# Performance work log

Hardware: AMD Instinct MI355X
Metric: run time of the kernel (lower is better)

Reference implementation:

```python
"""Hybrid autoregressive decoder trunk of DEPTH layers (Hymba-style parallel head groups).

Each layer, with adaLN shift/scale/gate taken from a per-sequence conditioning vector c:
  x += 1/2 * g1 * SwiGLU(mod1(RMSNorm(x)))                       # macaron half-step FFN
  x += g2 * W_out [ DiffAttn heads | S5 SSM groups ](mod2(RMSNorm(x)))  # parallel head groups
  x += 1/2 * g3 * SwiGLU(mod3(RMSNorm(x)))                       # macaron half-step FFN
The attention and SSM head groups read one combined input projection, and their outputs are
concatenated into one output projection. Differential attention uses QK-norm and a T5
relative-position bias table shared by all layers. Everything is causal.
Inputs: x (BATCH, SEQ, D_MODEL) float32, c (BATCH, D_MODEL) float32, plus parameters.
Output: (BATCH, SEQ, D_MODEL).
"""
import math
import jax, jax.numpy as jnp
from jax import lax

D_MODEL = 2048
BATCH = 1
SEQ = 8192
DEPTH = 2

MIX_WIDTH = D_MODEL
ATT_WIDTH = MIX_WIDTH // 2
SSM_WIDTH = MIX_WIDTH - ATT_WIDTH
DIFF_HEAD_DIM = 64
V_HEAD_DIM = 2 * DIFF_HEAD_DIM
N_ATT_HEADS = ATT_WIDTH // V_HEAD_DIM
SSM_GROUP = 16
N_SSM_GROUPS = SSM_WIDTH // SSM_GROUP
SSM_STATE = 64
IN_WIDTH = 3 * ATT_WIDTH + SSM_WIDTH
D_FF = 256 * ((8 * D_MODEL // 3 + 255) // 256)
N_BUCKETS = 32
MAX_DISTANCE = 128
Q_BLOCK = 128
N_COND = 9
NORM_EPS = 1e-6
SUBLN_EPS = 1e-5
NEG_INF = -1e30


def rms_norm(x, g, eps=NORM_EPS):
    xf = x.astype(jnp.float32)
    y = xf * lax.rsqrt(jnp.mean(xf * xf, axis=-1, keepdims=True) + eps)
    return (y * g.astype(jnp.float32)).astype(x.dtype)


def modulate(h, shift, scale):
    return h * (1.0 + scale[:, None, :]) + shift[:, None, :]


def swiglu(h, w_gate, w_up, w_down):
    return (jax.nn.silu(h @ w_gate) * (h @ w_up)) @ w_down


def t5_causal_buckets(dist):
    max_exact = N_BUCKETS // 2
    d = jnp.maximum(dist, 1).astype(jnp.float32)
    large = max_exact + (jnp.log(d / max_exact) / math.log(MAX_DISTANCE / max_exact)
                         * (N_BUCKETS - max_exact)).astype(jnp.int32)
    large = jnp.minimum(large, N_BUCKETS - 1)
    return jnp.where(dist < max_exact, dist, large)


def diff_attention(q, k, v, bias_dist, lam):
    b, L = q.shape[0], q.shape[1]
    nb = L // Q_BLOCK
    scale = DIFF_HEAD_DIM ** -0.5
    k_pos = jnp.arange(L)
    q_blocks = q.reshape(b, nb, Q_BLOCK, N_ATT_HEADS, 2, DIFF_HEAD_DIM).transpose(1, 0, 2, 3, 4, 5)

    def one_block(args):
        q_blk, idx = args
        q_pos = idx * Q_BLOCK + jnp.arange(Q_BLOCK)
        dist = q_pos[:, None] - k_pos[None, :]
        s = jnp.einsum('bqhme,bkhme->bhmqk', q_blk, k).astype(jnp.float32) * scale
        bias = bias_dist[jnp.clip(dist, 0, L - 1)].transpose(2, 0, 1)
        s = jnp.where(dist >= 0, s + bias[None, :, None], NEG_INF)
        p = jax.nn.softmax(s, axis=-1)
        a = p[:, :, 0] - lam * p[:, :, 1]
        return jnp.einsum('bhqk,bkhd->bqhd', a.astype(v.dtype), v)

    o = lax.map(one_block, (q_blocks, jnp.arange(nb)))
    return o.transpose(1, 0, 2, 3, 4).reshape(b, L, N_ATT_HEADS, V_HEAD_DIM)


def ssm_combine(e1, e2):
    a1, b1 = e1
    a2, b2 = e2
    return a1 * a2, a2 * b1 + b2


def s5_ssm(u, lam_re, lam_im, log_step, b_re, b_im, c_re, c_im, d):
    f32 = jnp.float32
    uf = u.astype(f32)
    lam = lax.complex(jnp.minimum(lam_re.astype(f32), -1e-4), lam_im.astype(f32))
    step = jnp.exp(log_step.astype(f32))[:, None]
    lam_bar = jnp.exp(lam * step)
    b_bar = ((lam_bar - 1.0) / lam)[:, :, None] * lax.complex(b_re.astype(f32), b_im.astype(f32))
    bu = jnp.einsum('blgh,gph->blgp', uf.astype(jnp.complex64), b_bar)
    a = jnp.broadcast_to(lam_bar, bu.shape)
    _, states = lax.associative_scan(ssm_combine, (a, bu), axis=1)
    cm = lax.complex(c_re.astype(f32), c_im.astype(f32))
    y = jnp.einsum('blgp,ghp->blgh', states, cm).real + d.astype(f32) * uf
    return y.astype(u.dtype)


def hybrid_mixer(h, bias_dist, layer_idx, w_in, w_out, q_norm_g, k_norm_g,
                 lq1, lk1, lq2, lk2, subln_g,
                 lam_re, lam_im, log_step, b_re, b_im, c_re, c_im, d, glu_w, glu_b):
    b, L = h.shape[0], h.shape[1]
    proj = h @ w_in
    q, k, v, u = jnp.split(proj, [ATT_WIDTH, 2 * ATT_WIDTH, 3 * ATT_WIDTH], axis=-1)
    q = rms_norm(q.reshape(b, L, N_ATT_HEADS, 2, DIFF_HEAD_DIM), q_norm_g)
    k = rms_norm(k.reshape(b, L, N_ATT_HEADS, 2, DIFF_HEAD_DIM), k_norm_g)
    v = v.reshape(b, L, N_ATT_HEADS, V_HEAD_DIM)
    lam_init = 0.8 - 0.6 * math.exp(-0.3 * layer_idx)
    f32 = jnp.float32
    lam = (jnp.exp(jnp.sum(lq1.astype(f32) * lk1.astype(f32)))
           - jnp.exp(jnp.sum(lq2.astype(f32) * lk2.astype(f32))) + lam_init)
    att = diff_attention(q, k, v, bias_dist, lam)
    att = (rms_norm(att, subln_g, SUBLN_EPS) * (1.0 - lam_init)).reshape(b, L, ATT_WIDTH)
    y = s5_ssm(u.reshape(b, L, N_SSM_GROUPS, SSM_GROUP), lam_re, lam_im, log_step,
               b_re, b_im, c_re, c_im, d)
    y = jax.nn.gelu(y.reshape(b, L, SSM_WIDTH))
    y = y * jax.nn.sigmoid(y @ glu_w + glu_b)
    return jnp.concatenate([att, y], axis=-1) @ w_out


def setup_inputs(seed: int = 0) -> dict:
    key = jax.random.key(seed)
    ks = jax.random.split(key, 32)
    f32 = jnp.float32

    def nrm(k, shape, scale):
        return jax.random.normal(k, shape, f32) * scale

    P, G, Hc = SSM_STATE, N_SSM_GROUPS, SSM_GROUP
    lam_im0 = math.pi * jnp.arange(P, dtype=f32)
    return {
        'x': nrm(ks[0], (BATCH, SEQ, D_MODEL), 1.0),
        'c': nrm(ks[1], (BATCH, D_MODEL), 1.0),
        'rel_bias': nrm(ks[2], (N_BUCKETS, N_ATT_HEADS), 0.5),
        'ada_w': nrm(ks[3], (DEPTH, D_MODEL, N_COND * D_MODEL), D_MODEL ** -0.5),
        'ada_b': nrm(ks[4], (DEPTH, N_COND * D_MODEL), 0.02),
        'norm_g': 1.0 + nrm(ks[5], (DEPTH, 3, D_MODEL), 0.02),
        'ffn1_w_gate': nrm(ks[6], (DEPTH, D_MODEL, D_FF), D_MODEL ** -0.5),
        'ffn1_w_up': nrm(ks[7], (DEPTH, D_MODEL, D_FF), D_MODEL ** -0.5),
        'ffn1_w_down': nrm(ks[8], (DEPTH, D_FF, D_MODEL), D_FF ** -0.5),
        'ffn2_w_gate': nrm(ks[9], (DEPTH, D_MODEL, D_FF), D_MODEL ** -0.5),
        'ffn2_w_up': nrm(ks[10], (DEPTH, D_MODEL, D_FF), D_MODEL ** -0.5),
        'ffn2_w_down': nrm(ks[11], (DEPTH, D_FF, D_MODEL), D_FF ** -0.5),
        'w_in': nrm(ks[12], (DEPTH, D_MODEL, IN_WIDTH), D_MODEL ** -0.5),
        'w_out': nrm(ks[13], (DEPTH, MIX_WIDTH, D_MODEL), MIX_WIDTH ** -0.5),
        'q_norm_g': 1.0 + nrm(ks[14], (DEPTH, DIFF_HEAD_DIM), 0.02),
        'k_norm_g': 1.0 + nrm(ks[15], (DEPTH, DIFF_HEAD_DIM), 0.02),
        'lambda_q1': nrm(ks[16], (DEPTH, DIFF_HEAD_DIM), 0.1),
        'lambda_k1': nrm(ks[17], (DEPTH, DIFF_HEAD_DIM), 0.1),
        'lambda_q2': nrm(ks[18], (DEPTH, DIFF_HEAD_DIM), 0.1),
        'lambda_k2': nrm(ks[19], (DEPTH, DIFF_HEAD_DIM), 0.1),
        'subln_g': 1.0 + nrm(ks[20], (DEPTH, V_HEAD_DIM), 0.02),
        'ssm_lambda_re': -0.5 + nrm(ks[21], (DEPTH, G, P), 0.01),
        'ssm_lambda_im': lam_im0 + nrm(ks[22], (DEPTH, G, P), 0.01),
        'ssm_log_step': jax.random.uniform(ks[23], (DEPTH, G), f32,
                                           math.log(1e-3), math.log(1e-1)),
        'ssm_b_re': nrm(ks[24], (DEPTH, G, P, Hc), (2.0 * Hc) ** -0.5),
        'ssm_b_im': nrm(ks[25], (DEPTH, G, P, Hc), (2.0 * Hc) ** -0.5),
        'ssm_c_re': nrm(ks[26], (DEPTH, G, Hc, P), (2.0 * P) ** -0.5),
        'ssm_c_im': nrm(ks[27], (DEPTH, G, Hc, P), (2.0 * P) ** -0.5),
        'ssm_d': nrm(ks[28], (DEPTH, G, Hc), 1.0),
        'ssm_glu_w': nrm(ks[29], (DEPTH, SSM_WIDTH, SSM_WIDTH), SSM_WIDTH ** -0.5),
        'ssm_glu_b': nrm(ks[30], (DEPTH, SSM_WIDTH), 0.02),
    }


def reference(x, c, rel_bias, ada_w, ada_b, norm_g,
              ffn1_w_gate, ffn1_w_up, ffn1_w_down, ffn2_w_gate, ffn2_w_up, ffn2_w_down,
              w_in, w_out, q_norm_g, k_norm_g, lambda_q1, lambda_k1, lambda_q2, lambda_k2,
              subln_g, ssm_lambda_re, ssm_lambda_im, ssm_log_step,
              ssm_b_re, ssm_b_im, ssm_c_re, ssm_c_im, ssm_d, ssm_glu_w, ssm_glu_b):
    L = x.shape[1]
    bias_dist = rel_bias.astype(jnp.float32)[t5_causal_buckets(jnp.arange(L, dtype=jnp.int32))]
    cond = jax.nn.silu(c)
    for i in range(DEPTH):
        mod = cond @ ada_w[i] + ada_b[i]
        sh1, sc1, g1, sh2, sc2, g2, sh3, sc3, g3 = jnp.split(mod, N_COND, axis=-1)
        h = modulate(rms_norm(x, norm_g[i, 0]), sh1, sc1)
        x = x + 0.5 * g1[:, None, :] * swiglu(h, ffn1_w_gate[i], ffn1_w_up[i], ffn1_w_down[i])
        h = modulate(rms_norm(x, norm_g[i, 1]), sh2, sc2)
        m = hybrid_mixer(h, bias_dist, i, w_in[i], w_out[i], q_norm_g[i], k_norm_g[i],
                         lambda_q1[i], lambda_k1[i], lambda_q2[i], lambda_k2[i], subln_g[i],
                         ssm_lambda_re[i], ssm_lambda_im[i], ssm_log_step[i],
                         ssm_b_re[i], ssm_b_im[i], ssm_c_re[i], ssm_c_im[i], ssm_d[i],
                         ssm_glu_w[i], ssm_glu_b[i])
        x = x + g2[:, None, :] * m
        h = modulate(rms_norm(x, norm_g[i, 2]), sh3, sc3)
        x = x + 0.5 * g3[:, None, :] * swiglu(h, ffn2_w_gate[i], ffn2_w_up[i], ffn2_w_down[i])
    return x
```

## Files before the change

kernel.hip:

```cpp
#include <hip/hip_runtime.h>
#include <hip/hip_cooperative_groups.h>
#include <cstdio>
#include <cstdint>
namespace cg = cooperative_groups;
#ifndef MK_ONE_LAUNCH
#define MK_ONE_LAUNCH 1
#endif
namespace pg8 {
#define PG8_LAS __attribute__((address_space(3)))
typedef unsigned short bf16_t;
typedef short bf16x8 __attribute__((ext_vector_type(8)));
typedef float f32x4 __attribute__((ext_vector_type(4)));
typedef unsigned u32x4 __attribute__((ext_vector_type(4)));
constexpr int BM = 256, BK = 64, HALF = 128, HTB = HALF * BK * 2  , STAGE_BYTES = 8 * HTB, NXCD = 8, WGM = 8;

__host__ __device__ __forceinline__ int lds_byte(int r, int c) { const int st = (r >> 4) * 2 + (c >> 5), rr = r & 15, cc = c & 31, ob = rr * 64 + cc * 2; return st * 1024 + (ob ^ (((ob >> 9) & 1) << 5)); }
__host__ __device__ __forceinline__ void stage_rc(int b, int& R, int& C) { const int st = b / 1024, sb = b % 1024, swz = sb ^ (((sb >> 9) & 1) << 5); R = (st >> 1) * 16 + swz / 64; C = (st & 1) * 32 + (swz % 64) / 2; }
__host__ __device__ __forceinline__ int perm32(int rho) { const int n = rho >> 4, i = rho & 15; return 8 * (i >> 2) + 4 * n + (i & 3); }

struct Unit { int pm, pn; };
struct Gemm { const bf16_t* A; const bf16_t* Bt; int M, N, K; };

struct StaticOrder {
    int nM, nN, nwg, G, c;
// ... 363 lines not shown
  WAIT_BAR(3);
  qkt(pA0,pA1,Kbase,qr,negm,r32,hi);asm volatile("s_nop 15\n\ts_nop 7":"+v"(pA0),"+v"(pA1));CMASK(pA0,pA1,0);
  START(pA0,pA1);
  _Pragma("unroll") for(int r=0;r<16;++r)pA1[r]=__builtin_amdgcn_exp2f(pA1[r]);
  WAIT_BAR(0);
  DMA_K(3,0);DMA_V(1,SLOTB);
  ROT();
  kload8(kf,kp0+sl_cur);
  WAIT_BAR(2);
  s16x4 vlo[8],vhi[8]; u32x4 pw0,pw1,pw2,pw3;
  #define PKW(P,B) cvtpk_s(P[B],P[B+1])
  #define PAF(k) __builtin_bit_cast(bf16x8,pw##k)
  #define VFR(i) (bf16x8){vlo[i][0],vlo[i][1],vlo[i][2],vlo[i][3],vhi[i][0],vhi[i][1],vhi[i][2],vhi[i][3]}
  #define PIN(x) asm volatile("":"+v"(x))
  #define MX3(a,b,c) __builtin_fmaxf(__builtin_fmaxf((a),(b)),(c))
  #define GAPA(MF,A0,A1,A2,A3,W0,W1,PW) do{ MF; sacc+=A0; sacc+=A1; sacc+=A2; sacc+=A3; PIN(sacc); W0; W1; PIN(PW); SBAR(); }while(0)
  #define EX(v) __builtin_amdgcn_exp2f(v)
  #define GAPB(MF,X,B) do{ MF; X[B]=EX(X[B]); X[B+1]=EX(X[B+1]); X[B+2]=EX(X[B+2]); X[B+3]=EX(X[B+3]); PIN(X); SBAR(); }while(0)
  #define VRD(i) do{ vlo[i]=vtr(vp_+(((i)>>2)*4096+((i)&3)*1024)); vhi[i]=vtr(vp_+(((i)>>2)*4096+((i)&3)*1024+512)); }while(0)
  #define KRD(G,j) do{ if(G){ kload2(kf,kp0+sl_next,j); SBAR(); } }while(0)
  #define STEP(C0,C1,P0,P1,t,GK,GV,GL) do{ SBAR(); \
    const lds_cptr vp_=vp0+sl_prev; \
    VRD(0); SBAR(); float sacc=(P0[0]+P0[1]); \
    GAPA(C0=__builtin_amdgcn_mfma_f32_32x32x16_bf16(kf[0],qr[0],negm,0,0,0), P0[2],P0[3],P0[4],P0[5],     pw0[0]=PKW(P0,0), pw0[1]=PKW(P0,2), pw0); \
    VRD(4); SBAR(); GAPA(C1=__builtin_amdgcn_mfma_f32_32x32x16_bf16(kf[1],qr[0],negm,0,0,0), P0[6],P0[7],P0[8],P0[9],     pw0[2]=PKW(P0,4), pw0[3]=PKW(P0,6), pw0); \
    VRD(1); SBAR(); GAPA(C0=__builtin_amdgcn_mfma_f32_32x32x16_bf16(kf[2],qr[1],C0,0,0,0),   P0[10],P0[11],P0[12],P0[13], pw1[0]=PKW(P0,8), pw1[1]=PKW(P0,10), pw1); \
    VRD(5); SBAR(); GAPA(C1=__builtin_amdgcn_mfma_f32_32x32x16_bf16(kf[3],qr[1],C1,0,0,0),   P0[14],P0[15],P1[0],P1[1],   pw1[2]=PKW(P0,12),pw1[3]=PKW(P0,14), pw1); \
    VRD(2); SBAR(); GAPA(C0=__builtin_amdgcn_mfma_f32_32x32x16_bf16(kf[4],qr[2],C0,0,0,0),   P1[2],P1[3],P1[4],P1[5],     pw2[0]=PKW(P1,0), pw2[1]=PKW(P1,2), pw2); \
    VRD(6); SBAR(); GAPA(C1=__builtin_amdgcn_mfma_f32_32x32x16_bf16(kf[5],qr[2],C1,0,0,0),   P1[6],P1[7],P1[8],P1[9],     pw2[2]=PKW(P1,4), pw2[3]=PKW(P1,6), pw2); \
    VRD(3); SBAR(); GAPA(C0=__builtin_amdgcn_mfma_f32_32x32x16_bf16(kf[6],qr[3],C0,0,0,0),   P1[10],P1[11],P1[12],P1[13], pw3[0]=PKW(P1,8), pw3[1]=PKW(P1,10), pw3); \
    VRD(7); SBAR(); GAPA(C1=__builtin_amdgcn_mfma_f32_32x32x16_bf16(kf[7],qr[3],C1,0,0,0),   P1[14],P1[15],0.f,0.f,       pw3[2]=PKW(P1,12),pw3[3]=PKW(P1,14), pw3); \
    l_reg+=sacc; \
    if(GK){DMA_K((t)+3,sl_cur);} if(GV){DMA_V((t)+1,sl_next);} \
    CMASK(C0,C1,t); \
    { float a=MX3(C0[0],C0[1],C1[0]),b=MX3(C0[2],C0[3],C1[1]); a=MX3(a,C1[2],C1[3]); \
      _Pragma("unroll") for(int r=4;r<16;r+=4){a=MX3(a,C0[r],C0[r+1]);b=MX3(b,C0[r+2],C0[r+3]);a=MX3(a,C1[r],C1[r+1]);b=MX3(b,C1[r+2],C1[r+3]);} \
      float rm=__builtin_fmaxf(a,b); { auto rr=__builtin_amdgcn_permlane32_swap(__float_as_uint(rm),__float_as_uint(rm),false,false); rm=__builtin_fmaxf(__uint_as_float(rr[0]),__uint_as_float(rr[1])); } \
      resc=false; \
      if(__builtin_expect(__any(rm>(float)THRL),0)){ const float dl=__builtin_fmaxf(rm,0.f); mhat+=dl; \
        _Pragma("unroll") for(int r=0;r<16;++r){C0[r]-=dl;C1[r]-=dl;} \
        _Pragma("unroll") for(int r=0;r<16;++r)negm[r]=-mhat; asm volatile("":"+v"(negm)); \
        const float f=__builtin_amdgcn_exp2f(-dl); l_reg*=f; if(hi==0)wsf[r32]=f; resc=true; } } \
    SBAR(); \
    GAPB(o[0]=__builtin_amdgcn_mfma_f32_32x32x16_bf16(PAF(0),VFR(0),o[0],0,0,0), C0,0); \
    GAPB(o[1]=__builtin_amdgcn_mfma_f32_32x32x16_bf16(PAF(0),VFR(4),o[1],0,0,0), C0,4); \
    KRD(GL,0); GAPB(o[0]=__builtin_amdgcn_mfma_f32_32x32x16_bf16(PAF(1),VFR(1),o[0],0,0,0), C0,8); \
    KRD(GL,1); GAPB(o[1]=__builtin_amdgcn_mfma_f32_32x32x16_bf16(PAF(1),VFR(5),o[1],0,0,0), C0,12); \
    KRD(GL,2); GAPB(o[0]=__builtin_amdgcn_mfma_f32_32x32x16_bf16(PAF(2),VFR(2),o[0],0,0,0), C1,0); \
    KRD(GL,3); GAPB(o[1]=__builtin_amdgcn_mfma_f32_32x32x16_bf16(PAF(2),VFR(6),o[1],0,0,0), C1,4); \
    GAPB(o[0]=__builtin_amdgcn_mfma_f32_32x32x16_bf16(PAF(3),VFR(3),o[0],0,0,0), C1,8); \
    GAPB(o[1]=__builtin_amdgcn_mfma_f32_32x32x16_bf16(PAF(3),VFR(7),o[1],0,0,0), C1,12); \
    }while(0)
  int t=1;
  #undef CMASK
  #define CMASK(P0,P1,t) do{}while(0)
  for(;t+7<NT;t+=2){
    STEP(pB0,pB1,pA0,pA1,t,true,true,true);     WAIT_BAR(2); RESC(); ROT();
    STEP(pA0,pA1,pB0,pB1,t+1,true,true,true);   WAIT_BAR(2); RESC(); ROT();
  }
  #undef CMASK
  #define CMASK(P0,P1,t) do{int jb_=(t)-(NT-4); if(jb_>=-2)cmask(P0,P1,jb_,qrel,hi,btab);}while(0)
  #define ENDW(tt) do{ if((tt)+3<NT){WAIT_BAR(2);} else if((tt)+2<NT){WAIT_BAR(1);} else {WAIT_BAR(0);} }while(0)
  for(;t+1<NT;t+=2){
    STEP(pB0,pB1,pA0,pA1,t,(t+3<NT),(t+1<NT),(t+1<NT));       ENDW(t);   RESC(); ROT();
    STEP(pA0,pA1,pB0,pB1,t+1,(t+4<NT),(t+2<NT),(t+2<NT));     ENDW(t+1); RESC(); ROT();
  }
  STEP(pB0,pB1,pA0,pA1,NT-1,false,false,false); RESC();
  { float sacc=pB0[0]+pB0[1]; _Pragma("unroll") for(int r=2;r<16;++r)sacc+=pB0[r]; _Pragma("unroll") for(int r=0;r<16;++r)sacc+=pB1[r]; l_reg+=sacc;
    pw0=(u32x4){PKW(pB0,0),PKW(pB0,2),PKW(pB0,4),PKW(pB0,6)};pw1=(u32x4){PKW(pB0,8),PKW(pB0,10),PKW(pB0,12),PKW(pB0,14)};pw2=(u32x4){PKW(pB1,0),PKW(pB1,2),PKW(pB1,4),PKW(pB1,6)};pw3=(u32x4){PKW(pB1,8),PKW(pB1,10),PKW(pB1,12),PKW(pB1,14)};
    SBAR(); pv(o,vb0+sl_cur,PAF(0),PAF(1),PAF(2),PAF(3)); }
  #undef PKW
  #undef PAF
  #undef VFR
  #undef PIN
  #undef MX3
  #undef GAPA
  #undef GAPB
  #undef EX
  #undef VRD
  #undef KRD
  #undef STEP
  #undef ENDW
  {auto rr=__builtin_amdgcn_permlane32_swap(__float_as_uint(l_reg),__float_as_uint(l_reg),false,false);l_reg=__uint_as_float(rr[0])+__uint_as_float(rr[1]);}
  if(hi==0)wsf[32+r32]=l_reg;asm volatile("s_waitcnt lgkmcnt(0)":::"memory");
  float rli[16];
  #pragma unroll
  for(int r=0;r<16;++r)rli[r]=__builtin_amdgcn_rcpf(wsf[32+crow(r,hi)]);
  bf16*Ow=O+(rowbase+q0+wid*QBLK)*OPITCH+ocol;
  { bf16*stg=(bf16*)(shm+LDS_OST)+wid*2048;
    #pragma unroll
    for(int r=0;r<16;++r){const int orow=crow(r,hi);
      #pragma unroll
      for(int d0=0;d0<2;++d0)stg[orow*64+d0*32+r32]=__float2bfloat16(o[d0][r]*rli[r]);}
    asm volatile("s_waitcnt lgkmcnt(0)":::"memory");
    #pragma unroll
    for(int i=0;i<4;++i){const int row=i*8+(lane>>3),ch=lane&7; const u32x4 v=*(const u32x4*)(stg+row*64+ch*8); ATTN_STORE16(Ow+(long)row*OPITCH+ch*8,v);} }
  asm volatile("s_waitcnt lgkmcnt(0)\n\ts_barrier":::"memory");
  #undef DMA_K
  #undef DMA_V
  #undef CMASK
  #undef START
  #undef RESC
  #undef ROT
}
constexpr int ATTN_LDS_BYTES=LDS_BYTES;
struct AttnTensors { const bf16* Q; const bf16* K; const bf16* V; bf16* O; const float* biasd; };
template<int THRL=8> __device__ __forceinline__ void attn_phase(char*lds,const AttnTensors&T,int vcu){
  const int inst=vcu>>3, s=vcu&7;
  for(int i=0;i<4;++i){ const int qb=(i==0)?s:(i==1)?15-s:(i==2)?16+s:31-s;
    attn_unit<THRL>((inst>>1)*64,(inst>>2)*128+(inst&1)*64,inst*64,inst>>2,qb,T.Q,T.K,T.V,T.O,T.biasd,lds); }
}
#undef SBAR
#undef WAIT_BAR
}
constexpr int NWAVES = 8;
constexpr int SEQ = 8192, DM = 2048, DFF = 5632, INW = 4096, AW = 1024, SW = 1024, NCOND = 9, DEPTH = 2;
constexpr int NG = 64, NP = 64, HC = 16;
constexpr int SCHUNK = 256, NCHUNK = SEQ / SCHUNK;
constexpr float LOG2E = 1.4426950408889634f;
constexpr size_t MiB = 1u << 20;
constexpr size_t WS_CTL = 0, CTL_ZERO_BYTES = 1 * MiB;
constexpr size_t WS_BIASD = 1 * MiB;
constexpr size_t WS_XEND = 2 * MiB;
constexpr size_t WS_WGU = 8 * MiB;
constexpr size_t WS_WD = WS_WGU + 4 * 44 * MiB;
constexpr size_t WS_WIN = WS_WD + 4 * 22 * MiB;
constexpr size_t WS_WOUT = WS_WIN + 2 * 16 * MiB;
constexpr size_t WS_WGLU = WS_WOUT + 2 * 8 * MiB;
constexpr size_t WS_H = WS_WGLU + 2 * 2 * MiB;
constexpr size_t WS_ACT = WS_H + 32 * MiB;
constexpr size_t WS_Q = WS_ACT + 88 * MiB;
constexpr size_t WS_K = WS_Q + 16 * MiB, WS_V = WS_K + 16 * MiB, WS_U = WS_V + 16 * MiB;
constexpr size_t WS_OP = WS_U + 16 * MiB;
constexpr size_t WS_CAT = WS_OP + 32 * MiB;
constexpr size_t WS_YG = WS_CAT + 32 * MiB;
constexpr size_t WS_END = WS_YG + 16 * MiB;
constexpr int RING_BYTES = 131072, LDS_BYTES = 147456;

#define LAS __attribute__((address_space(3)))
typedef unsigned short bf16;
typedef unsigned v4u __attribute__((ext_vector_type(4)));
typedef unsigned v2u __attribute__((ext_vector_type(2)));
typedef float f32x4 __attribute__((ext_vector_type(4)));
typedef float f32x2v __attribute__((ext_vector_type(2)));
typedef short bf16x8 __attribute__((ext_vector_type(8)));
#define LDS_WAIT() asm volatile("s_waitcnt lgkmcnt(0)" ::: "memory")
__device__ __forceinline__ unsigned pk2(float lo, float hi) { return pg8::cvt_pk_bf16(lo, hi); }
__device__ __forceinline__ float wave_sum(float v) {
#pragma unroll
    for (int o = 1; o < 64; o <<= 1) v += __shfl_xor(v, o);
    return v;
}

struct Frame {
    LAS unsigned char* lds;
    int tid, lane, wave, vcu, G;
};
__device__ __forceinline__ Frame frame_opaque(const Frame& F0) { Frame F = F0; asm volatile("" : "+v"(F.tid)); F.lane = F.tid & 63; return F; }

__device__ __forceinline__ void p0_transpose_item(const float* W, int K, int N, bf16* WT, int k0, int n0, int drow0, LAS float* scr, int lane) {
#pragma unroll 8
    for (int i = 0; i < 32; ++i) { const int kk = 2 * i + (lane >> 5); scr[kk * 33 + (lane & 31)] = W[(size_t)(k0 + kk) * N + n0 + (lane & 31)]; }
    LDS_WAIT(); asm volatile("" ::: "memory");
    const int c = lane & 7;
#pragma unroll
    for (int j = 0; j < 4; ++j) { const int n = (lane >> 3) + 8 * j; const LAS float* s = scr + (8 * c) * 33 + n;
        v4u o; o.x = pk2(s[0 * 33], s[1 * 33]); o.y = pk2(s[2 * 33], s[3 * 33]); o.z = pk2(s[4 * 33], s[5 * 33]); o.w = pk2(s[6 * 33], s[7 * 33]);
        *(v4u*)(WT + (size_t)(drow0 + n) * K + k0 + 8 * c) = o; }
    LDS_WAIT(); asm volatile("" ::: "memory");
}
__device__ __forceinline__ void p0_matrix_item(const float* W, int K, int N, bf16* WT, int mode, int item, LAS float* scr, int lane) {
    const int nblk = N / 32, kb = item / nblk, nb = item % nblk, k0 = 64 * kb, n0 = 32 * nb;
    int drow0 = n0;
    if (mode == 1 || mode == 2) drow0 = (n0 >> 7) * 256 + (mode - 1) * 128 + (n0 & 127);
    else if (mode == 3 && n0 < 2048) { const int pn = n0 >> 8, cc = n0 & 255; drow0 = pn * 256 + ((cc >> 5) & 1) * 128 + (cc >> 6) * 32; }
    p0_transpose_item(W, K, N, WT, k0, n0, drow0, scr, lane);
}
struct In { const float* p[31]; };
__device__ __forceinline__ const float* inp(int i) { const float* const __attribute__((address_space(4)))* t = (const float* const __attribute__((address_space(4)))*)__builtin_amdgcn_kernarg_segment_ptr(); asm volatile("" : "+s"(t)); return t[i]; }
__device__ __forceinline__ int t5_bucket(int d) {
    if (d < 16) return d;
    int b = 16; b += d >= 19; b += d >= 21; b += d >= 24; b += d >= 27; b += d >= 31; b += d >= 35; b += d >= 40; b += d >= 46; b += d >= 52; b += d >= 59; b += d >= 67; b += d >= 77; b += d >= 87; b += d >= 99; b += d >= 113;
    return b;
}
__device__ __forceinline__ void p0_prologue(const Frame& F0, unsigned char* ws) { const Frame F = frame_opaque(F0);
    LAS float* scr = (LAS float*)(F.lds + F.wave * 16384);
    const int gw = F.vcu * NWAVES + F.wave, NGW = F.G * NWAVES;
    if (blockIdx.x == 0) { float* bd = (float*)(ws + WS_BIASD); const float* rb = inp(2);
        for (int i = F.tid; i < 1024; i += NWAVES * 64) { const int h = i >> 7, d = i & 127; bd[i] = (rb[t5_bucket(d) * 8 + h] - rb[31 * 8 + h]) * LOG2E; } }
    { float* mod = (float*)(ws + WS_CTL); const float* cvec = inp(1);
      for (int it = gw; it < 144 * 16; it += NGW) { const int cb = it % 144, kc = it / 144, layer = cb / 72, col = (cb % 72) * 256 + F.lane * 4;
          const float* W = inp(3) + ((size_t)layer * DM + kc * 128) * (NCOND * DM) + col;
          f32x4 acc = (f32x4){0.f, 0.f, 0.f, 0.f}; if (kc == 0) acc = *(const f32x4*)(inp(4) + layer * (NCOND * DM) + col);
#pragma unroll 8
          for (int kk = 0; kk < 128; ++kk) { const float cv = cvec[kc * 128 + kk]; const float sv = cv * pg8::sigmoid_f(cv); acc += sv * *(const f32x4*)(W + (size_t)kk * (NCOND * DM)); }
          float* dst = mod + layer * (NCOND * DM) + col; atomicAdd(dst, acc[0]); atomicAdd(dst + 1, acc[1]); atomicAdd(dst + 2, acc[2]); atomicAdd(dst + 3, acc[3]); } }
    constexpr int I_F = (DM / 64) * (DFF / 32), I_IN = (DM / 64) * (INW / 32), I_OUT = (DM / 64) * (DM / 32), I_GLU = (SW / 64) * (SW / 32);
    constexpr int PER_LAYER = 6 * I_F + I_IN + I_OUT + I_GLU;
    for (int it = gw; it < DEPTH * PER_LAYER; it += NGW) {
        const int li = it / PER_LAYER; int r = it % PER_LAYER;
        const size_t fo = (size_t)li * DM * DFF;
        bf16* wgu1 = (bf16*)(ws + WS_WGU) + (size_t)(li * 2 + 0) * 2 * DFF * DM; bf16* wgu2 = (bf16*)(ws + WS_WGU) + (size_t)(li * 2 + 1) * 2 * DFF * DM;
        bf16* wd1 = (bf16*)(ws + WS_WD) + (size_t)(li * 2 + 0) * DM * DFF; bf16* wd2 = (bf16*)(ws + WS_WD) + (size_t)(li * 2 + 1) * DM * DFF;
        if (r < I_F) { p0_matrix_item(inp(6) + fo, DM, DFF, wgu1, 1, r, scr, F.lane); continue; } r -= I_F;
        if (r < I_F) { p0_matrix_item(inp(7) + fo, DM, DFF, wgu1, 2, r, scr, F.lane); continue; } r -= I_F;
        if (r < I_F) { p0_matrix_item(inp(8) + fo, DFF, DM, wd1, 0, r, scr, F.lane); continue; } r -= I_F;
        if (r < I_F) { p0_matrix_item(inp(9) + fo, DM, DFF, wgu2, 1, r, scr, F.lane); continue; } r -= I_F;
        if (r < I_F) { p0_matrix_item(inp(10) + fo, DM, DFF, wgu2, 2, r, scr, F.lane); continue; } r -= I_F;
        if (r < I_F) { p0_matrix_item(inp(11) + fo, DFF, DM, wd2, 0, r, scr, F.lane); continue; } r -= I_F;
        if (r < I_IN) { p0_matrix_item(inp(12) + (size_t)li * DM * INW, DM, INW, (bf16*)(ws + WS_WIN) + (size_t)li * INW * DM, 3, r, scr, F.lane); continue; } r -= I_IN;
        if (r < I_OUT) { p0_matrix_item(inp(13) + (size_t)li * DM * DM, DM, DM, (bf16*)(ws + WS_WOUT) + (size_t)li * DM * DM, 0, r, scr, F.lane); continue; } r -= I_OUT;
        p0_matrix_item(inp(29) + (size_t)li * SW * SW, SW, SW, (bf16*)(ws + WS_WGLU) + (size_t)li * SW * SW, 0, r, scr, F.lane);
    }
}

__device__ __forceinline__ void norm_phase(const Frame& F0, const float* xin, const float* gnorm, const float* shift, const float* scale, bf16* H) { const Frame F = frame_opaque(F0);
    const int gw = F.vcu * NWAVES + F.wave, NGW = F.G * NWAVES;
    f32x4 gam[8], sh[8];
#pragma unroll
    for (int j = 0; j < 8; ++j) { const int idx = 4 * F.lane + 256 * j; gam[j] = *(const f32x4*)(gnorm + idx) * (1.0f + *(const f32x4*)(scale + idx)); sh[j] = *(const f32x4*)(shift + idx); }
    for (int m = gw; m < SEQ; m += NGW) {
        const f32x4* xr = (const f32x4*)(xin + (size_t)m * DM) + F.lane;
        f32x4 v[8]; float s = 0.f;
#pragma unroll
        for (int j = 0; j < 8; ++j) { v[j] = xr[64 * j]; s += (v[j].x * v[j].x + v[j].y * v[j].y) + (v[j].z * v[j].z + v[j].w * v[j].w); }
        const float rstd = __builtin_amdgcn_rsqf(wave_sum(s) * (1.0f / DM) + 1e-6f);
        v2u* o8 = (v2u*)(H + (size_t)m * DM) + F.lane;
#pragma unroll
        for (int j = 0; j < 8; ++j) { const f32x4 y = v[j] * rstd * gam[j] + sh[j]; v2u w; w.x = pk2(y.x, y.y); w.y = pk2(y.z, y.w); o8[64 * j] = w; }
    }
}

__device__ __forceinline__ void combine_phase(const Frame& F0, const bf16* OP, bf16* CAT, const float* lq1, const float* lk1, const float* lq2, const float* lk2, const float* subg, float lam_init) { const Frame F = frame_opaque(F0);
    const int gw = F.vcu * NWAVES + F.wave, NGW = F.G * NWAVES;
    const float lam = expf(wave_sum(lq1[F.lane] * lk1[F.lane])) - expf(wave_sum(lq2[F.lane] * lk2[F.lane])) + lam_init;
    const int h = F.lane >> 3, j0 = (F.lane & 7) * 16;
    float gs[16];
#pragma unroll
    for (int i = 0; i < 16; ++i) gs[i] = subg[j0 + i] * (1.0f - lam_init);
    for (int m = gw; m < SEQ; m += NGW) {
        const bf16* p1 = OP + (size_t)m * 2048 + (2 * h) * 128 + j0; const bf16* p2 = p1 + 128;
        const v4u a0 = *(const v4u*)p1, a1 = *(const v4u*)(p1 + 8), b0 = *(const v4u*)p2, b1 = *(const v4u*)(p2 + 8);
        float o[16];
#pragma unroll
        for (int i = 0; i < 4; ++i) { o[2 * i] = pg8::bf_lo(a0[i]) - lam * pg8::bf_lo(b0[i]); o[2 * i + 1] = pg8::bf_hi(a0[i]) - lam * pg8::bf_hi(b0[i]);
                                      o[8 + 2 * i] = pg8::bf_lo(a1[i]) - lam * pg8::bf_lo(b1[i]); o[8 + 2 * i + 1] = pg8::bf_hi(a1[i]) - lam * pg8::bf_hi(b1[i]); }
        float ss = 0.f;
#pragma unroll
        for (int i = 0; i < 16; ++i) ss += o[i] * o[i];
        ss += __shfl_xor(ss, 1); ss += __shfl_xor(ss, 2); ss += __shfl_xor(ss, 4);
        const float r = __builtin_amdgcn_rsqf(ss * (1.0f / 128.0f) + 1e-5f);
        v4u w0, w1;
#pragma unroll
        for (int i = 0; i < 4; ++i) { w0[i] = pk2(o[2 * i] * r * gs[2 * i], o[2 * i + 1] * r * gs[2 * i + 1]); w1[i] = pk2(o[8 + 2 * i] * r * gs[8 + 2 * i], o[8 + 2 * i + 1] * r * gs[8 + 2 * i + 1]); }
        bf16* q = CAT + (size_t)m * 2048 + h * 128 + j0; *(v4u*)q = w0; *(v4u*)(q + 8) = w1;
    }
}

struct SsmP { const float *lam_re, *lam_im, *log_step, *b_re, *b_im, *c_re, *c_im, *dv; };
__device__ __forceinline__ void cexp_s(float lr, float li, float s, float& er, float& ei) {
    const float m = expf(lr * s);
    double tr = (double)li * (double)s * 0.15915494309189535; tr -= floor(tr);
    const float a = (float)(tr * 6.283185307179586);
    float sn, cs; sincosf(a, &sn, &cs); er = m * cs; ei = m * sn;
}
__device__ __forceinline__ void ssm_lam(const SsmP& P, int g, int p, float& lr, float& li, float& step) {
    lr = fminf(P.lam_re[g * NP + p], -1e-4f); li = P.lam_im[g * NP + p]; step = expf(P.log_step[g]);
}
__device__ __forceinline__ void ssm_bfrag(const SsmP& P, int g, int lane, bf16x8 (&bfr)[8]) {
    const int q = lane >> 4, ci = lane & 15, hb = 8 * (q & 1);
#pragma unroll
    for (int pb = 0; pb < 4; ++pb) { const int p = 16 * pb + ci; float lr, li, step, ar, ai; ssm_lam(P, g, p, lr, li, step); cexp_s(lr, li, step, ar, ai);
        const float nr = ar - 1.0f, ni = ai, den = 1.0f / (lr * lr + li * li); const float cr = (nr * lr + ni * li) * den, cim = (ni * lr - nr * li) * den;
        const float* br = P.b_re + ((size_t)g * NP + p) * HC + hb; const float* bi = P.b_im + ((size_t)g * NP + p) * HC + hb;
        const f32x4 r0 = *(const f32x4*)br, r1 = *(const f32x4*)(br + 4), i0 = *(const f32x4*)bi, i1 = *(const f32x4*)(bi + 4);
        const f32x4 re0 = cr * r0 - cim * i0, re1 = cr * r1 - cim * i1, im0 = cr * i0 + cim * r0, im1 = cr * i1 + cim * r1;
        v4u wr_, wi_; wr_.x = pk2(re0[0], re0[1]); wr_.y = pk2(re0[2], re0[3]); wr_.z = pk2(re1[0], re1[1]); wr_.w = pk2(re1[2], re1[3]);
        wi_.x = pk2(im0[0], im0[1]); wi_.y = pk2(im0[2], im0[3]); wi_.z = pk2(im1[0], im1[1]); wi_.w = pk2(im1[2], im1[3]);
        if (q >= 2) { wr_ = (v4u){0u, 0u, 0u, 0u}; wi_ = (v4u){0u, 0u, 0u, 0u}; }
        bfr[pb] = __builtin_bit_cast(bf16x8, wr_); bfr[4 + pb] = __builtin_bit_cast(bf16x8, wi_); }
}
constexpr int BU_STRIDE = 132, XB_STRIDE = 136;
__device__ __forceinline__ void ssm_bu_to_lds(bf16x8 af, const bf16x8 (&bfr)[8], LAS float* bu, int lane) {
    const int q = lane >> 4, ci = lane & 15;
#pragma unroll
    for (int nb = 0; nb < 8; ++nb) { const f32x4 d = __builtin_amdgcn_mfma_f32_16x16x32_bf16(af, bfr[nb], (f32x4){0.f, 0.f, 0.f, 0.f}, 0, 0, 0);
#pragma unroll
        for (int r = 0; r < 4; ++r) bu[(4 * q + r) * BU_STRIDE + 16 * nb + ci] = d[r]; }
}
__device__ __forceinline__ bf16x8 ssm_load_u(const bf16* U, int g, int t, int q) {
    bf16x8 af = (bf16x8){0, 0, 0, 0, 0, 0, 0, 0};
    if (q < 2) af = *(const bf16x8*)(U + (size_t)t * SW + g * HC + 8 * q);
    return af;
}
__device__ __forceinline__ void ssm_pass1(const Frame& F0, const SsmP& P, const bf16* U, float* XEND) { const Frame F = frame_opaque(F0);
    const int gw = F.vcu * NWAVES + F.wave, NGW = F.G * NWAVES, lane = F.lane, q = lane >> 4, ci = lane & 15;
    LAS float* bu = (LAS float*)(F.lds + F.wave * 16384);
    for (int it = gw; it < NG * NCHUNK; it += NGW) { const int g = it / NCHUNK, c = it % NCHUNK, t0 = c * SCHUNK;
        bf16x8 bfr[8]; ssm_bfrag(P, g, lane, bfr);
        float lr, li, step, ar, ai; ssm_lam(P, g, lane, lr, li, step); cexp_s(lr, li, step, ar, ai);
        float xr = 0.f, xi = 0.f;
        bf16x8 af = ssm_load_u(U, g, t0 + ci, q);
        for (int sb = 0; sb < SCHUNK / 16; ++sb) {
            ssm_bu_to_lds(af, bfr, bu, lane);
            if (sb + 1 < SCHUNK / 16) af = ssm_load_u(U, g, t0 + (sb + 1) * 16 + ci, q);
            LDS_WAIT();
#pragma unroll
            for (int tt = 0; tt < 16; ++tt) { const float br_ = bu[tt * BU_STRIDE + lane], bi_ = bu[tt * BU_STRIDE + 64 + lane];
                const float nxr = ar * xr - ai * xi + br_, nxi = ar * xi + ai * xr + bi_; xr = nxr; xi = nxi; }
            LDS_WAIT();
        }
        *(f32x2v*)(XEND + ((size_t)it * NP + lane) * 2) = (f32x2v){xr, xi};
    }
}
__device__ __forceinline__ float gelu_tanh(float x) {
    const float z = x + 0.044715f * x * x * x;
    return x * __builtin_amdgcn_rcpf(1.0f + __builtin_amdgcn_exp2f(-2.0f * 0.7978845608028654f * LOG2E * z));
}
__device__ __forceinline__ void ssm_pass2(const Frame& F0, const SsmP& P, const bf16* U, const float* XEND, bf16* YG) { const Frame F = frame_opaque(F0);
    const int gw = F.vcu * NWAVES + F.wave, NGW = F.G * NWAVES, lane = F.lane, q = lane >> 4, ci = lane & 15;
    LAS float* bu = (LAS float*)(F.lds + F.wave * 16384);
    LAS bf16* xb = (LAS bf16*)(F.lds + F.wave * 16384 + 16 * BU_STRIDE * 4);
    for (int it = gw; it < NG * NCHUNK; it += NGW) { const int g = it / NCHUNK, c = it % NCHUNK, t0 = c * SCHUNK;
        bf16x8 bfr[8]; ssm_bfrag(P, g, lane, bfr);
        float lr, li, step, ar, ai; ssm_lam(P, g, lane, lr, li, step); cexp_s(lr, li, step, ar, ai);
        float xr = 0.f, xi = 0.f;
        { float aTr, aTi; cexp_s(lr, li, step * (float)SCHUNK, aTr, aTi);
          for (int cc = 0; cc < c; ++cc) { const f32x2v e = *(const f32x2v*)(XEND + ((size_t)(g * NCHUNK + cc) * NP + lane) * 2);
              const float nxr = aTr * xr - aTi * xi + e.x, nxi = aTr * xi + aTi * xr + e.y; xr = nxr; xi = nxi; } }
        bf16x8 cf[4];
#pragma unroll
        for (int kb = 0; kb < 4; ++kb) { const float* src = (kb < 2 ? P.c_re : P.c_im) + ((size_t)g * HC + ci) * NP + 32 * (kb & 1) + 8 * q; const float sg = kb < 2 ? 1.0f : -1.0f;
            const f32x4 a = *(const f32x4*)src * sg, b = *(const f32x4*)(src + 4) * sg;
            v4u w; w.x = pk2(a[0], a[1]); w.y = pk2(a[2], a[3]); w.z = pk2(b[0], b[1]); w.w = pk2(b[2], b[3]); cf[kb] = __builtin_bit_cast(bf16x8, w); }
        const f32x4 dv4 = *(const f32x4*)(P.dv + g * HC + 4 * q);
        bf16x8 af = ssm_load_u(U, g, t0 + ci, q);
        for (int sb = 0; sb < SCHUNK / 16; ++sb) {
            ssm_bu_to_lds(af, bfr, bu, lane);
            if (sb + 1 < SCHUNK / 16) af = ssm_load_u(U, g, t0 + (sb + 1) * 16 + ci, q);
            const int t = t0 + sb * 16 + ci;
            const v2u uu = *(const v2u*)(U + (size_t)t * SW + g * HC + 4 * q);
            LDS_WAIT();
#pragma unroll
            for (int tt = 0; tt < 16; ++tt) { const float br_ = bu[tt * BU_STRIDE + lane], bi_ = bu[tt * BU_STRIDE + 64 + lane];
                const float nxr = ar * xr - ai * xi + br_, nxi = ar * xi + ai * xr + bi_; xr = nxr; xi = nxi;
                const unsigned pk = pk2(xr, xi); xb[tt * XB_STRIDE + lane] = (bf16)(pk & 0xffffu); xb[tt * XB_STRIDE + 64 + lane] = (bf16)(pk >> 16); }
            LDS_WAIT();
            f32x4 yd = (f32x4){0.f, 0.f, 0.f, 0.f};
#pragma unroll
            for (int kb = 0; kb < 4; ++kb) { const bf16x8 xf = *(const LAS bf16x8*)(xb + ci * XB_STRIDE + 32 * kb + 8 * q); yd = __builtin_amdgcn_mfma_f32_16x16x32_bf16(cf[kb], xf, yd, 0, 0, 0); }
            const float y0 = gelu_tanh(yd[0] + dv4[0] * pg8::bf_lo(uu.x)), y1 = gelu_tanh(yd[1] + dv4[1] * pg8::bf_hi(uu.x));
            const float y2 = gelu_tanh(yd[2] + dv4[2] * pg8::bf_lo(uu.y)), y3 = gelu_tanh(yd[3] + dv4[3] * pg8::bf_hi(uu.y));
            v2u w; w.x = pk2(y0, y1); w.y = pk2(y2, y3);
            *(v2u*)(YG + (size_t)t * SW + g * HC + 4 * q) = w;
            LDS_WAIT();
        }
    }
}

struct Args { In in; float* out; unsigned char* ws; int ph_lo, ph_hi; };
constexpr int N_PHASES = 1 + 12 * DEPTH;
__global__ void __launch_bounds__(NWAVES * 64, 2) mega_fwd(Args args) {
    extern __shared__ __attribute__((aligned(16))) unsigned char lds[];
    cg::grid_group grid = cg::this_grid();
    Frame F;
    F.lds = (LAS unsigned char*)lds;
    F.tid = threadIdx.x; F.lane = F.tid & 63; F.wave = __builtin_amdgcn_readfirstlane(F.tid >> 6);
    F.G = gridDim.x; { const int bx = blockIdx.x; F.vcu = (F.G % 8 == 0) ? (bx % 8) * (F.G / 8) + bx / 8 : bx; }
    const int lo = args.ph_lo, hi = args.ph_hi;
    int ph = 0;
#define PH_ON (ph >= lo && ph < hi)
#define PH_END do { if (ph >= lo && ph + 1 < hi) grid.sync(); ++ph; } while (0)
#define PH_LOCALS unsigned char* ws = args.ws; float* xout = args.out; int li = li_, f = f_; asm volatile("" : "+s"(ws), "+s"(xout), "+s"(li), "+s"(f)); \
    const float* md = (const float*)(ws + WS_CTL) + li * (NCOND * DM); const float* ng = inp(5) + (size_t)li * 3 * DM; const int sub = f == 0 ? 0 : 2; \
    const float* xcur = (li == 0 && f == 0) ? inp(0) : (const float*)xout; (void)md; (void)ng; (void)sub; (void)xcur;

    if (PH_ON) p0_prologue(F, args.ws);
    PH_END;

    for (int li_ = 0; li_ < DEPTH; ++li_) {
        for (int f_ = 0; f_ < 2; ++f_) {
            if (PH_ON) { PH_LOCALS; norm_phase(F, xcur, ng + sub * DM, md + (3 * sub) * DM, md + (3 * sub + 1) * DM, (bf16*)(ws + WS_H)); }
            PH_END;
            if (PH_ON) { PH_LOCALS; pg8::Gemm g{(const bf16*)(ws + WS_H), (const bf16*)(ws + WS_WGU) + (size_t)(li * 2 + f) * 2 * DFF * DM, SEQ, 2 * DFF, DM}; pg8::StaticOrder S; S.init(SEQ, 2 * DFF, F.G, (int)blockIdx.x);
                pg8::EpiSwiGlu E{(bf16*)(ws + WS_ACT), DFF};
                pg8::gemm_phase<pg8::EpiSwiGlu, pg8::StaticOrder, true, true>(F.lds, g, S, E); }
            PH_END;
            if (PH_ON) { PH_LOCALS; pg8::Gemm g{(const bf16*)(ws + WS_ACT), (const bf16*)(ws + WS_WD) + (size_t)(li * 2 + f) * DM * DFF, SEQ, DM, DFF}; pg8::StaticOrder S; S.init(SEQ, DM, F.G, (int)blockIdx.x);
                pg8::EpiResGate E{xcur, xout, md + (3 * sub + 2) * DM, 0.5f, DM};
                pg8::gemm_phase<pg8::EpiResGate, pg8::StaticOrder, true, true>(F.lds, g, S, E); }
            PH_END;
            if (f_ == 1) break;
            if (PH_ON) { PH_LOCALS; norm_phase(F, xout, ng + 1 * DM, md + 3 * DM, md + 4 * DM, (bf16*)(ws + WS_H)); }
            PH_END;
            if (PH_ON) { PH_LOCALS; pg8::Gemm g{(const bf16*)(ws + WS_H), (const bf16*)(ws + WS_WIN) + (size_t)li * INW * DM, SEQ, INW, DM}; pg8::StaticOrder S; S.init(SEQ, INW, F.G, (int)blockIdx.x);
                pg8::EpiWin E{(bf16*)(ws + WS_Q), (bf16*)(ws + WS_K), (bf16*)(ws + WS_V), (bf16*)(ws + WS_U), inp(14) + li * 64, inp(15) + li * 64, attn_body::C2};
                pg8::gemm_phase<pg8::EpiWin, pg8::StaticOrder, true, true>(F.lds, g, S, E); }
            PH_END;
#define SSM_PARAMS SsmP P{inp(21) + (size_t)li * NG * NP, inp(22) + (size_t)li * NG * NP, inp(23) + li * NG, inp(24) + (size_t)li * NG * NP * HC, inp(25) + (size_t)li * NG * NP * HC, \
                   inp(26) + (size_t)li * NG * HC * NP, inp(27) + (size_t)li * NG * HC * NP, inp(28) + li * NG * HC}
            if (PH_ON) { PH_LOCALS;
#ifndef NO_ATTN
                { const attn_body::AttnTensors AT{(const attn_body::bf16*)(ws + WS_Q), (const attn_body::bf16*)(ws + WS_K), (const attn_body::bf16*)(ws + WS_V), (attn_body::bf16*)(ws + WS_OP), (const float*)(ws + WS_BIASD)};
                  attn_body::attn_phase<8>((char*)lds, AT, F.vcu); }
#endif
#ifndef NO_SSM
                { SSM_PARAMS; ssm_pass1(F, P, (const bf16*)(ws + WS_U), (float*)(ws + WS_XEND)); }
#endif
                }
            PH_END;
            if (PH_ON) { PH_LOCALS; combine_phase(F, (const bf16*)(ws + WS_OP), (bf16*)(ws + WS_CAT), inp(16) + li * 64, inp(17) + li * 64, inp(18) + li * 64, inp(19) + li * 64, inp(20) + li * 128, li == 0 ? 0.2f : 0.35550906759096924f);
#ifndef NO_SSM
                { SSM_PARAMS; ssm_pass2(F, P, (const bf16*)(ws + WS_U), (const float*)(ws + WS_XEND), (bf16*)(ws + WS_YG)); }
#endif
                }
            PH_END;
            if (PH_ON) { PH_LOCALS; pg8::Gemm g{(const bf16*)(ws + WS_YG), (const bf16*)(ws + WS_WGLU) + (size_t)li * SW * SW, SEQ, SW, SW}; pg8::StaticOrder S; S.init(SEQ, SW, F.G, (int)blockIdx.x);
                pg8::EpiGlu E{(const bf16*)(ws + WS_YG), (bf16*)(ws + WS_CAT), inp(30) + li * SW};
                pg8::gemm_phase<pg8::EpiGlu, pg8::StaticOrder, true, true>(F.lds, g, S, E); }
            PH_END;
            if (PH_ON) { PH_LOCALS; pg8::Gemm g{(const bf16*)(ws + WS_CAT), (const bf16*)(ws + WS_WOUT) + (size_t)li * DM * DM, SEQ, DM, DM}; pg8::StaticOrder S; S.init(SEQ, DM, F.G, (int)blockIdx.x);
                pg8::EpiResGate E{xout, xout, md + 5 * DM, 1.0f, DM};
                pg8::gemm_phase<pg8::EpiResGate, pg8::StaticOrder, true, true>(F.lds, g, S, E); }
            PH_END;
        }
    }
#undef PH_ON
#undef PH_END
#undef PH_LOCALS
#undef SSM_PARAMS
}

extern "C" void kernel_launch(void* const* d_in, const int* in_sizes, int n_in, void* d_out, int out_size, void* d_ws, size_t ws_size, hipStream_t stream) {
    static int grid = 0;
    if (grid == 0) {
        if (n_in != 31 || in_sizes[0] != SEQ * DM || out_size != SEQ * DM || ws_size < WS_END) { fprintf(stderr, "kernel_launch: unexpected shapes (n_in %d, in0 %d, out %d, ws %zu < %zu?); nothing launched\n", n_in, n_in > 0 ? in_sizes[0] : -1, out_size, ws_size, (size_t)WS_END); grid = -1; return; }
        int dev = 0, cus = 0, per_cu = 0;
        if (hipGetDevice(&dev) != hipSuccess || hipDeviceGetAttribute(&cus, hipDeviceAttributeMultiprocessorCount, dev) != hipSuccess) { fprintf(stderr, "kernel_launch: device query failed\n"); grid = -1; return; }
        if (hipFuncSetAttribute((const void*)mega_fwd, hipFuncAttributeMaxDynamicSharedMemorySize, LDS_BYTES) != hipSuccess) { fprintf(stderr, "kernel_launch: hipFuncSetAttribute failed\n"); grid = -1; return; }
        if (hipOccupancyMaxActiveBlocksPerMultiprocessor(&per_cu, (const void*)mega_fwd, NWAVES * 64, LDS_BYTES) != hipSuccess || per_cu < 1) { fprintf(stderr, "kernel_launch: occupancy query says %d\n", per_cu); per_cu = 1; }
        (void)hipGetLastError();
        grid = cus;
        if (grid != 256) { fprintf(stderr, "kernel_launch: built for a 256-CU device, got %d\n", grid); grid = -1; return; }
    }
    if (grid < 0) return;
    if (hipMemsetAsync((char*)d_ws + WS_CTL, 0, CTL_ZERO_BYTES, stream) != hipSuccess) { fprintf(stderr, "kernel_launch: memset failed\n"); return; }
    Args a{};
    for (int i = 0; i < 31; ++i) a.in.p[i] = (const float*)d_in[i];
    a.out = (float*)d_out; a.ws = (unsigned char*)d_ws;
#if MK_ONE_LAUNCH
    a.ph_lo = 0; a.ph_hi = N_PHASES;
    void* kargs[] = {&a};
    hipError_t e = hipLaunchCooperativeKernel((const void*)mega_fwd, dim3(grid), dim3(NWAVES * 64), kargs, LDS_BYTES, stream);
    if (e != hipSuccess) fprintf(stderr, "kernel_launch: cooperative launch failed: %s\n", hipGetErrorString(e));
#else
    for (int ph = 0; ph < N_PHASES; ++ph) { a.ph_lo = ph; a.ph_hi = ph + 1;
        hipLaunchKernelGGL(mega_fwd, dim3(grid), dim3(NWAVES * 64), LDS_BYTES, stream, a);
        const hipError_t le = hipPeekAtLastError();
        if (le != hipSuccess) { fprintf(stderr, "kernel_launch: launch %d failed: %s\n", ph, hipGetErrorName(le)); break; } }
#endif
}
```

Measured before the change: 4.013 ms.

## Replace cooperative grid.sync with hierarchical per-XCD atomic barrier

Replaces every grid-wide sync between phases after the first with a custom two-level barrier. Workgroups first arrive on a per-XCD counter, and one leader per XCD then arrives on a top-level counter, with generation words used for release. The aim is to cut the cost of the roughly two dozen grid barriers in the persistent megakernel by keeping most atomic traffic within an XCD. The risks are added correctness complexity, spin timeouts that can fall through silently, and reliance on the barrier words in the workspace being zero at launch.

```diff
diff --git a/kernel.hip b/kernel.hip
--- a/kernel.hip
+++ b/kernel.hip
@@ -539,6 +539,77 @@
     return v;
 }
 
+#define RLX_AGENT __ATOMIC_RELAXED, __HIP_MEMORY_SCOPE_AGENT
+constexpr int CW_BAR = 65536;
+constexpr int MISC_OFF = LDS_BYTES - 64;
+#define XB_TMO      128
+#define XB_XCNT(j)  (256  + 64 * (j))
+#define XB_XSUB(j)  (1280 + 64 * (j))
+#define XB_XGEN(j)  (2304 + 64 * (j))
+#define XB_TOP      3328
+#define XB_TOPGEN   3392
+#define XCD_BAR_WORDS 3456
+#define XB_SPIN_CAP (1u << 18)
+
+__device__ __forceinline__ unsigned xb_ld(unsigned* p)              { return __hip_atomic_load(p, __ATOMIC_RELAXED, __HIP_MEMORY_SCOPE_AGENT); }
+__device__ __forceinline__ unsigned xb_add(unsigned* p, unsigned v) { return __hip_atomic_fetch_add(p, v, __ATOMIC_RELAXED, __HIP_MEMORY_SCOPE_AGENT); }
+__device__ __forceinline__ unsigned xb_xcc_id() { return (unsigned)__builtin_amdgcn_s_getreg((3 << 11) | 20) & 0xFu; }
+#define XB_SPIN(cond, bar) do { unsigned _sp = 0; while (cond) { __builtin_amdgcn_s_sleep(1); \
+    if ((++_sp & 255u) == 0u) { if (xb_ld(&(bar)[XB_TMO])) break; if (_sp > XB_SPIN_CAP) { atomicAdd(&(bar)[XB_TMO], 1u); break; } } } } while (0)
+
+struct XcdBarrier {
+    unsigned* bar; unsigned x;
+    volatile LAS unsigned* st;
+};
+
+__device__ __forceinline__ XcdBarrier xcd_barrier_post(unsigned* bar, volatile LAS unsigned* st) {
+    XcdBarrier b; b.bar = bar; b.x = xb_xcc_id(); b.st = st;
+    if (threadIdx.x == 0) (void)xb_add(&bar[XB_XCNT(b.x)], 1u);
+    return b;
+}
+__device__ __forceinline__ void xcd_barrier_complete(unsigned* bar, unsigned x, unsigned& nloc, unsigned& nx) {
+    const unsigned G = gridDim.x * gridDim.y * gridDim.z;
+    unsigned sum, cnt, mine, sp = 0u;
+    for (;;) {
+        sum = 0u; cnt = 0u; mine = 0u;
+#pragma unroll
+        for (unsigned j = 0; j < 16; ++j) { const unsigned c = xb_ld(&bar[XB_XCNT(j)]); sum += c; cnt += (c > 0u) ? 1u : 0u; mine = (j == x) ? c : mine; }
+        if (sum == G) break;
+        __builtin_amdgcn_s_sleep(1);
+        if ((++sp & 255u) == 0u) { if (xb_ld(&bar[XB_TMO])) break; if (sp > XB_SPIN_CAP) { atomicAdd(&bar[XB_TMO], 1u); break; } }
+    }
+    nloc = mine > 0u ? mine : 1u; nx = cnt > 0u ? cnt : 1u;
+}
+
+__device__ __forceinline__ void xcd_barrier(const XcdBarrier& b) {
+    asm volatile("s_waitcnt vmcnt(0)" ::: "memory");
+    __syncthreads();
+    if (threadIdx.x == 0) {
+        unsigned* bar = b.bar;
+        __builtin_amdgcn_s_waitcnt(0);
+        unsigned nloc = b.st[0], nx = b.st[1];
+        if (nloc == 0u) { xcd_barrier_complete(bar, b.x, nloc, nx); b.st[0] = nloc; b.st[1] = nx; }
+        const unsigned old = xb_add(&bar[XB_XSUB(b.x)], 1u);
+        const unsigned gen = old / nloc;
+        if (old + 1u == (gen + 1u) * nloc) {
+            __builtin_amdgcn_fence(__ATOMIC_RELEASE, "agent");
+            asm volatile("s_waitcnt vmcnt(0)" ::: "memory");
+            const unsigned og = xb_add(&bar[XB_TOP], 1u);
+            const unsigned tg = og / nx;
+            if (og + 1u == (tg + 1u) * nx) xb_add(&bar[XB_TOPGEN], 1u);
+            else XB_SPIN(xb_ld(&bar[XB_TOPGEN]) == tg, bar);
+            __builtin_amdgcn_fence(__ATOMIC_ACQUIRE, "agent");
+            xb_add(&bar[XB_XGEN(b.x)], 1u);
+            asm volatile("s_waitcnt vmcnt(0)" ::: "memory");
+        } else {
+            XB_SPIN(xb_ld(&bar[XB_XGEN(b.x)]) == gen, bar);
+            __builtin_amdgcn_fence(__ATOMIC_ACQUIRE, "agent");
+            asm volatile("s_waitcnt vmcnt(0)" ::: "memory");
+        }
+    }
+    __syncthreads();
+}
+
 struct Frame {
     LAS unsigned char* lds;
     int tid, lane, wave, vcu, G;
@@ -755,9 +826,12 @@
     F.tid = threadIdx.x; F.lane = F.tid & 63; F.wave = __builtin_amdgcn_readfirstlane(F.tid >> 6);
     F.G = gridDim.x; { const int bx = blockIdx.x; F.vcu = (F.G % 8 == 0) ? (bx % 8) * (F.G / 8) + bx / 8 : bx; }
     const int lo = args.ph_lo, hi = args.ph_hi;
+    if (F.tid < 16) ((LAS unsigned*)(F.lds + MISC_OFF))[F.tid] = 0u;
+    __syncthreads();
+    XcdBarrier bar = xcd_barrier_post((unsigned*)(args.ws + WS_CTL) + CW_BAR, (volatile LAS unsigned*)(F.lds + MISC_OFF));
     int ph = 0;
 #define PH_ON (ph >= lo && ph < hi)
-#define PH_END do { if (ph >= lo && ph + 1 < hi) grid.sync(); ++ph; } while (0)
+#define PH_END do { if (ph >= lo && ph + 1 < hi) { if (ph == 0) grid.sync(); else xcd_barrier(bar); } ++ph; } while (0)
 #define PH_LOCALS unsigned char* ws = args.ws; float* xout = args.out; int li = li_, f = f_; asm volatile("" : "+s"(ws), "+s"(xout), "+s"(li), "+s"(f)); \
     const float* md = (const float*)(ws + WS_CTL) + li * (NCOND * DM); const float* ng = inp(5) + (size_t)li * 3 * DM; const int sub = f == 0 ? 0 : 2; \
     const float* xcur = (li == 0 && f == 0) ? inp(0) : (const float*)xout; (void)md; (void)ng; (void)sub; (void)xcur;
```

Result: faster. 3.632 ms (-9.5%).
